# Kernel tuning notes

Measured on AMD Instinct MI355X. Metric: run time of the kernel, lower is better.

Reference implementation:

```python
"""Hybrid bidirectional encoder trunk: DEPTH layers, each = [adaLN-modulated RMSNorm -> parallel token mixers
(differential attention with ALiBi | bidirectional HGRN2 | bidirectional GLA) -> per-branch D_MODEL projections merged
by per-channel sigmoid gates -> output projection -> gated residual] then [adaLN-modulated RMSNorm -> squared-ReLU MLP
-> gated residual]; final RMSNorm.

Inputs:  x (BATCH, SEQ, D_MODEL) float32, c (BATCH, D_MODEL) float32 conditioning vector, plus stacked per-layer params.
Output:  (BATCH, SEQ, D_MODEL).
"""
import math
import jax, jax.numpy as jnp
from jax import lax
import numpy as np

D_MODEL = 1024
BATCH = 32
SEQ = 2048
DEPTH = 4

DA_HEADS = 4
DA_HEAD_DIM = 64
DA_V_DIM = 2 * DA_HEAD_DIM
DA_QK_WIDTH = DA_HEADS * 2 * DA_HEAD_DIM
DA_WIDTH = DA_HEADS * DA_V_DIM
Q_BLOCK = 128
HB_HEADS = 4
HB_HEAD_DIM = 64
HB_WIDTH = HB_HEADS * HB_HEAD_DIM
MAX_NEG_LOGIT = 80.0
GC_HEADS = 4
GC_KEY_DIM = 32
GC_VAL_DIM = 64
GC_KEY_WIDTH = GC_HEADS * GC_KEY_DIM
GC_WIDTH = GC_HEADS * GC_VAL_DIM
GC_GATE_RANK = 16
GC_GATE_NORMALIZER = 16.0
CHUNK = 64
N_BRANCH = 3
D_FF = 4 * D_MODEL
N_MOD = 6
EPS = 1e-6

IN_SIZES = (DA_QK_WIDTH, DA_QK_WIDTH, DA_WIDTH,
            HB_WIDTH, HB_WIDTH, HB_WIDTH, HB_WIDTH, HB_WIDTH,
            GC_KEY_WIDTH, GC_KEY_WIDTH, GC_WIDTH, GC_WIDTH,
            GC_GATE_RANK, GC_GATE_RANK,
            N_BRANCH * D_MODEL)
D_IN = (2 * DA_QK_WIDTH + DA_WIDTH + 5 * HB_WIDTH + 2 * GC_KEY_WIDTH + 2 * GC_WIDTH
        + 2 * GC_GATE_RANK + N_BRANCH * D_MODEL)


def rms_norm(x, g):
    xf = x.astype(jnp.float32)
    y = xf * lax.rsqrt(jnp.mean(xf * xf, axis=-1, keepdims=True) + EPS)
    return (y * g.astype(jnp.float32)).astype(x.dtype)


def split_cols(t, sizes):
    offs = np.cumsum(sizes)[:-1].tolist()
    return jnp.split(t, offs, axis=-1)


def to_heads(t, n_heads):
    b, s, w = t.shape
    return t.reshape(b, s, n_heads, w // n_heads).transpose(0, 2, 1, 3)


def from_heads(t):
    b, n, s, h = t.shape
    return t.transpose(0, 2, 1, 3).reshape(b, s, n * h)


def alibi_slopes(n):
    return jnp.array([2.0 ** (-8.0 * (i + 1) / n) for i in range(n)], dtype=jnp.float32)


def diff_attention(q, k, v, lam, slopes):
    """q, k: (B,H,2,S,d); v: (B,H,S,2d). Returns (softmax1 - lam*softmax2) @ v, (B,H,S,2d).
    Both maps carry the symmetric ALiBi penalty -m_h*|t-s|; queries are swept in Q_BLOCK blocks."""
    b, h, _, s, d = q.shape
    nb = s // Q_BLOCK
    scale = d ** -0.5
    q_blocks = jnp.moveaxis(q.reshape(b, h, 2, nb, Q_BLOCK, d), 3, 0)
    starts = jnp.arange(nb, dtype=jnp.int32) * Q_BLOCK
    key_pos = jnp.arange(s, dtype=jnp.int32)

    def one_block(args):
        qb, start = args
        scores = jnp.einsum('bhiqd,bhikd->bhiqk', qb, k).astype(jnp.float32) * scale
        q_pos = start + jnp.arange(Q_BLOCK, dtype=jnp.int32)
        dist = jnp.abs(q_pos[:, None] - key_pos[None, :]).astype(jnp.float32)
        scores = scores - slopes[:, None, None, None] * dist
        p = jax.nn.softmax(scores, axis=-1)
        w = p[:, :, 0] - lam * p[:, :, 1]
        return jnp.einsum('bhqk,bhkv->bhqv', w.astype(v.dtype), v)

    out = lax.map(one_block, (q_blocks, starts))
    return jnp.moveaxis(out, 0, 2).reshape(b, h, s, v.shape[-1])


def chunk_scan(q, k, v, log_a):
    """Gated linear recurrence S_t = diag(a_t) S_{t-1} + k_t v_t^T, o_t = S_t^T q_t, in chunkwise form.
    q, k, log_a: (B,H,S,dk); v: (B,H,S,dv). Returns (B,H,S,dv) float32."""
    b, h, s, dk = q.shape
    dv = v.shape[-1]
    nc = s // CHUNK

    def to_chunks(t):
        return jnp.moveaxis(t.astype(jnp.float32).reshape(b, h, nc, CHUNK, t.shape[-1]), 2, 0)

    causal_in_chunk = jnp.tril(jnp.ones((CHUNK, CHUNK), dtype=bool))[:, :, None]

    def step(state, inp):
        qc, kc, vc, ac = inp
        cum = jnp.cumsum(ac, axis=2)
        o_inter = jnp.einsum('bhtk,bhkv->bhtv', qc * jnp.exp(cum), state)
        diff = cum[:, :, :, None, :] - cum[:, :, None, :, :]
        decay = jnp.where(causal_in_chunk, jnp.exp(jnp.where(causal_in_chunk, diff, 0.0)), 0.0)
        scores = jnp.einsum('bhtk,bhsk,bhtsk->bhts', qc, kc, decay)
        o_intra = jnp.einsum('bhts,bhsv->bhtv', scores, vc)
        last = cum[:, :, -1:, :]
        new_state = jnp.exp(last[:, :, 0, :])[..., None] * state + jnp.einsum(
            'bhsk,bhsv->bhkv', kc * jnp.exp(last - cum), vc)
        return new_state, o_inter + o_intra

    state0 = jnp.zeros((b, h, dk, dv), jnp.float32)
    _, o = lax.scan(step, state0, (to_chunks(q), to_chunks(k), to_chunks(v), to_chunks(log_a)))
    return jnp.moveaxis(o, 0, 2).reshape(b, h, s, dv)


def bidir_scan(q, k_fwd, k_bwd, v, la_fwd, la_bwd):
    """Forward scan + backward scan (separate decays / keys per direction), summed."""
    flip = lambda t: jnp.flip(t, axis=2)
    fwd = chunk_scan(q, k_fwd, v, la_fwd)
    bwd = flip(chunk_scan(flip(q), flip(k_bwd), flip(v), flip(la_bwd)))
    return (fwd + bwd).astype(q.dtype)


def mixer_diff_attn(q_cols, k_cols, v_cols, lam_params, subln_g, layer_idx):
    b, s, _ = q_cols.shape

    def qk_heads(t):
        return t.reshape(b, s, DA_HEADS, 2, DA_HEAD_DIM).transpose(0, 2, 3, 1, 4)

    q = qk_heads(q_cols)
    k = qk_heads(k_cols)
    v = to_heads(v_cols, DA_HEADS)
    lam_init = 0.8 - 0.6 * math.exp(-0.3 * layer_idx)
    lp = lam_params.astype(jnp.float32)
    lam = jnp.exp(jnp.sum(lp[0] * lp[1])) - jnp.exp(jnp.sum(lp[2] * lp[3])) + lam_init
    o = diff_attention(q, k, v, lam, alibi_slopes(DA_HEADS))
    o = rms_norm(o, subln_g) * (1.0 - lam_init)
    return from_heads(o)


def mixer_hgrn2(q_cols, f_fwd_cols, f_bwd_cols, i_cols, g_cols, lower_bound, norm_g):
    """lower_bound: (2, HB_WIDTH) forget-gate lower bounds (fwd, bwd) for this layer."""
    q = jax.nn.silu(to_heads(q_cols, HB_HEADS)) * HB_HEAD_DIM ** -0.5
    v = to_heads(i_cols, HB_HEADS)

    def forget(cols, lb):
        z = to_heads(cols, HB_HEADS).astype(jnp.float32)
        lbh = lb.reshape(HB_HEADS, 1, HB_HEAD_DIM)
        log_f = jax.nn.log_sigmoid(z) + jnp.log1p(lbh * jnp.exp(jnp.minimum(-z, MAX_NEG_LOGIT)))
        k = (1.0 - lbh) * jax.nn.sigmoid(-z)
        return k, log_f

    k_f, la_f = forget(f_fwd_cols, lower_bound[0])
    k_b, la_b = forget(f_bwd_cols, lower_bound[1])
    o = rms_norm(bidir_scan(q, k_f, k_b, v, la_f, la_b), norm_g)
    return from_heads(o) * jax.nn.silu(g_cols)


def mixer_gla(q_cols, k_cols, v_cols, g_cols, lr_fwd, lr_bwd, gate_w2, gate_b, norm_g):
    q = to_heads(q_cols, GC_HEADS) * GC_KEY_DIM ** -0.5
    k = to_heads(k_cols, GC_HEADS)
    v = to_heads(v_cols, GC_HEADS)

    def log_decay(lr, w2, bias):
        z = (jnp.einsum('bsr,rk->bsk', lr, w2) + bias).astype(jnp.float32)
        return to_heads(jax.nn.log_sigmoid(z) / GC_GATE_NORMALIZER, GC_HEADS)

    la_f = log_decay(lr_fwd, gate_w2[0], gate_b[0])
    la_b = log_decay(lr_bwd, gate_w2[1], gate_b[1])
    o = rms_norm(bidir_scan(q, k, k, v, la_f, la_b), norm_g)
    return from_heads(o) * jax.nn.silu(g_cols)


def setup_inputs(seed: int = 0) -> dict:
    key = jax.random.key(seed)
    ks = jax.random.split(key, 21)
    nrm = lambda k, shape, scale: jax.random.normal(k, shape, jnp.float32) * scale
    gain = lambda k, shape: 1.0 + 0.05 * jax.random.normal(k, shape, jnp.float32)
    return {
        "x": nrm(ks[0], (BATCH, SEQ, D_MODEL), 1.0),
        "c": nrm(ks[1], (BATCH, D_MODEL), 1.0),
        "ada_w": nrm(ks[2], (DEPTH, D_MODEL, N_MOD * D_MODEL), 0.5 * D_MODEL ** -0.5),
        "ada_b": nrm(ks[3], (DEPTH, N_MOD * D_MODEL), 0.02),
        "norm_mix_g": gain(ks[4], (DEPTH, D_MODEL)),
        "norm_mlp_g": gain(ks[5], (DEPTH, D_MODEL)),
        "w_in": nrm(ks[6], (DEPTH, D_MODEL, D_IN), D_MODEL ** -0.5),
        "diff_lambda": nrm(ks[7], (DEPTH, 4, DA_HEAD_DIM), 0.1),
        "diff_subln_g": gain(ks[8], (DEPTH, DA_V_DIM)),
        "hgrn_lb_logits": nrm(ks[9], (DEPTH, 2, HB_WIDTH), 0.1),
        "hgrn_norm_g": gain(ks[10], (DEPTH, HB_HEAD_DIM)),
        "gla_gate_w2": nrm(ks[11], (DEPTH, 2, GC_GATE_RANK, GC_KEY_WIDTH), GC_GATE_RANK ** -0.5),
        "gla_gate_b": nrm(ks[12], (DEPTH, 2, GC_KEY_WIDTH), 0.1),
        "gla_norm_g": gain(ks[13], (DEPTH, GC_VAL_DIM)),
        "w_up_a": nrm(ks[14], (DEPTH, DA_WIDTH, D_MODEL), DA_WIDTH ** -0.5),
        "w_up_b": nrm(ks[15], (DEPTH, HB_WIDTH, D_MODEL), HB_WIDTH ** -0.5),
        "w_up_c": nrm(ks[16], (DEPTH, GC_WIDTH, D_MODEL), GC_WIDTH ** -0.5),
        "w_out": nrm(ks[17], (DEPTH, D_MODEL, D_MODEL), D_MODEL ** -0.5),
        "mlp_w1": nrm(ks[18], (DEPTH, D_MODEL, D_FF), D_MODEL ** -0.5),
        "mlp_w2": nrm(ks[19], (DEPTH, D_FF, D_MODEL), D_FF ** -0.5),
        "final_norm_g": gain(ks[20], (D_MODEL,)),
    }


def reference(x, c, ada_w, ada_b, norm_mix_g, norm_mlp_g, w_in, diff_lambda, diff_subln_g,
              hgrn_lb_logits, hgrn_norm_g, gla_gate_w2, gla_gate_b, gla_norm_g,
              w_up_a, w_up_b, w_up_c, w_out, mlp_w1, mlp_w2, final_norm_g):
    lb_w = jax.nn.softmax(hgrn_lb_logits.astype(jnp.float32), axis=0)
    lower_bounds = jnp.cumsum(lb_w, axis=0) - lb_w[0:1]
    cond = jax.nn.silu(c)
    for l in range(DEPTH):
        mod = cond @ ada_w[l] + ada_b[l]
        sh_m, sc_m, gt_m, sh_f, sc_f, gt_f = [t[:, None, :] for t in jnp.split(mod, N_MOD, axis=-1)]

        h = rms_norm(x, norm_mix_g[l]) * (1.0 + sc_m) + sh_m
        proj = jnp.einsum('bsd,de->bse', h, w_in[l])
        (a_q, a_k, a_v, b_q, b_ff, b_fb, b_i, b_g,
         c_q, c_k, c_v, c_g, c_lrf, c_lrb, gates) = split_cols(proj, IN_SIZES)
        o_a = mixer_diff_attn(a_q, a_k, a_v, diff_lambda[l], diff_subln_g[l], l)
        o_b = mixer_hgrn2(b_q, b_ff, b_fb, b_i, b_g, lower_bounds[l], hgrn_norm_g[l])
        o_c = mixer_gla(c_q, c_k, c_v, c_g, c_lrf, c_lrb, gla_gate_w2[l], gla_gate_b[l], gla_norm_g[l])
        g_a, g_b, g_c = jnp.split(jax.nn.sigmoid(gates), N_BRANCH, axis=-1)
        merged = g_a * (o_a @ w_up_a[l]) + g_b * (o_b @ w_up_b[l]) + g_c * (o_c @ w_up_c[l])
        x = x + gt_m * (merged @ w_out[l])

        h = rms_norm(x, norm_mlp_g[l]) * (1.0 + sc_f) + sh_f
        x = x + gt_f * (jnp.square(jax.nn.relu(h @ mlp_w1[l])) @ mlp_w2[l])
    return rms_norm(x, final_norm_g)
```

## Files before the change

kernel.hip:

```cpp
#include <hip/hip_runtime.h>
#include <hip/hip_cooperative_groups.h>
#include <cstdio>
#include <cstdint>
namespace cg = cooperative_groups;

#define LAS __attribute__((address_space(3)))
typedef unsigned short bf16_t;
typedef short bf16x8 __attribute__((ext_vector_type(8)));
typedef float f32x4 __attribute__((ext_vector_type(4)));
typedef float f32x2 __attribute__((ext_vector_type(2)));
typedef float f32x16 __attribute__((ext_vector_type(16)));
typedef unsigned u32x4 __attribute__((ext_vector_type(4)));
typedef short s16x4 __attribute__((ext_vector_type(4)));
typedef unsigned char uchar;

constexpr int D = 1024, SEQ = 2048, BATCH = 32, DEPTH = 4, DIN = 6688, LDP = 6912, DFF = 4096, NMOD = 6;
constexpr int GB = 16, TG = GB * SEQ, NGRP = BATCH / GB;
constexpr int CQ = 0, CK = 512, CV = 1024, BQ = 1536, BFF = 1792, BFB = 2048, BI = 2304, BG = 2560;
constexpr int GQ = 2816, GK = 2944, GV = 3072, GG = 3328, GLF = 3584, GLB = 3600, GATE = 3616;
constexpr float EPS = 1e-6f, LOG2E = 1.4426950408889634f;
constexpr float QSCALE = 0.125f * LOG2E;

constexpr size_t MiB = 1u << 20;
constexpr size_t WS_CTL = 0;
// ... 223 lines not shown
    if constexpr (!ALIGN_EPI) { if (wr == 0) PG8_BAR; }
    PG8_BAR;
#undef PG8_SA
#undef PG8_SB
#undef PG8_STAGE
#undef PG8_LDA
#undef PG8_LDB
#undef PG8_MMA
#undef PG8_WAIT_V
#undef PG8_WAIT_L
#undef PG8_BAR
#undef PG8_SCHED
}
}

__device__ __forceinline__ int crow(int r, int hi) { return (r & 3) + 8 * (r >> 2) + 4 * hi; }
__device__ __forceinline__ s16x4 vtr(const LAS uchar* p) { return __builtin_bit_cast(s16x4, __builtin_amdgcn_ds_read_tr16_b64_v4i16((LAS s16x4*)p)); }
__device__ __forceinline__ float xhalf_max(float m) { auto rr = __builtin_amdgcn_permlane32_swap(__builtin_bit_cast(unsigned, m), __builtin_bit_cast(unsigned, m), false, false); return fmaxf(__builtin_bit_cast(float, rr[0]), __builtin_bit_cast(float, rr[1])); }
__device__ __forceinline__ float xhalf_sum(float m) { auto rr = __builtin_amdgcn_permlane32_swap(__builtin_bit_cast(unsigned, m), __builtin_bit_cast(unsigned, m), false, false); return __builtin_bit_cast(float, rr[0]) + __builtin_bit_cast(float, rr[1]); }

__device__ __forceinline__ void glds16(const void* gsrc, unsigned lds_dst) { unsigned keep;
    asm volatile("s_mov_b32 %0, m0\n\ts_mov_b32 m0, %2\n\ts_nop 0\n\tglobal_load_lds_dwordx4 %1, off\n\ts_mov_b32 m0, %0" : "=&s"(keep) : "v"(gsrc), "s"(lds_dst) : "memory"); }
constexpr int ATT_SLOT = 32768, ATT_WSF = 98304;
__device__ __forceinline__ void attn_unit(LAS uchar* lds, const bf16_t* proj, bf16_t* ocat, int bl, int h, int qb, float lam, float laminit, const float* sg) {
    const int tid = tid_fresh(), lane = tid & 63, r32 = lane & 31, hi = lane >> 5;
    const int wave = __builtin_amdgcn_readfirstlane(tid >> 6), mi = wave >> 2, rb = wave & 3;
    const size_t rowbase = (size_t)bl * SEQ;
    const int q0 = qb * 128 + rb * 32;
    const float m2 = exp2f(-2.f * (float)(h + 1)) * LOG2E;
    bf16x8 qf[4];
    { const bf16_t* qp = proj + (rowbase + q0 + r32) * LDP + CQ + h * 128 + mi * 64 + hi * 8;
#pragma unroll
      for (int d0 = 0; d0 < 4; ++d0) qf[d0] = *(const bf16x8*)(qp + d0 * 16); }
    const bf16_t* ksrc0 = proj + (rowbase + lane) * LDP + CK + h * 128 + wave * 8;
    const bf16_t* ksrc1 = ksrc0 + 64;
    const bf16_t* vsrc0 = proj + (rowbase + 16 * (wave & 3) + (lane >> 2)) * LDP + CV + h * 128 + (wave >> 2) * 32 + (lane & 3) * 8;
    const bf16_t* vsrc1 = vsrc0 + 64;
    const unsigned lds0 = (unsigned)(uintptr_t)lds + (unsigned)wave * 1024u;
#define ATT_ISSUE(t, sb) do { const size_t go_ = (size_t)(t) * 64 * LDP; const unsigned d_ = (unsigned)__builtin_amdgcn_readfirstlane((int)(lds0 + (unsigned)(sb))); \
        glds16(ksrc0 + go_, d_); glds16(ksrc1 + go_, d_ + 8192u); glds16(vsrc0 + go_, d_ + 16384u); glds16(vsrc1 + go_, d_ + 24576u); } while (0)
    LAS float* wsf = (LAS float*)(lds + ATT_WSF) + wave * 64;
    f32x16 o[4];
#pragma unroll
    for (int d = 0; d < 4; ++d)
#pragma unroll
        for (int r = 0; r < 16; ++r) o[d][r] = 0.f;
    float mhat = 0.f;
    f32x16 ol;
#pragma unroll
    for (int r = 0; r < 16; ++r) ol[r] = 0.f;
    const bf16x8 ones = (bf16x8){0x3F80, 0x3F80, 0x3F80, 0x3F80, 0x3F80, 0x3F80, 0x3F80, 0x3F80};
    const int kfo = (mi * 8 + hi) * 1024 + r32 * 16;
    const int vfo = 16384 + ((lane >> 4) & 1) * 32 + (lane & 3) * 8 + (4 * hi + ((lane & 15) >> 2)) * 64;
    ATT_ISSUE(0, 0); ATT_ISSUE(1, ATT_SLOT);
    int slot_c = 0, slot_n = 2 * ATT_SLOT;
    for (int t = 0; t < SEQ / 64; ++t) {
        if (t + 1 < SEQ / 64) asm volatile("s_waitcnt vmcnt(4) lgkmcnt(0)" ::: "memory"); else asm volatile("s_waitcnt vmcnt(0) lgkmcnt(0)" ::: "memory");
        __builtin_amdgcn_s_barrier();
        asm volatile("" ::: "memory");
        if (t + 2 < SEQ / 64) ATT_ISSUE(t + 2, slot_n);
        const LAS uchar* sl = lds + slot_c;
        { const int nx = slot_c + ATT_SLOT; slot_n = slot_c; slot_c = (nx == 3 * ATT_SLOT) ? 0 : nx; }
        const float dq = (float)(q0 + r32 - 64 * t - 4 * hi);
        f32x16 p0, p1;
#pragma unroll
        for (int r = 0; r < 16; ++r) { const float kc = (float)((r & 3) + 8 * (r >> 2));
            p0[r] = __builtin_fmaf(-m2, __builtin_fabsf(dq - kc), -mhat); p1[r] = __builtin_fmaf(-m2, __builtin_fabsf(dq - kc - 32.f), -mhat); }
#pragma unroll
        for (int d0 = 0; d0 < 4; ++d0) {
            const bf16x8 a0 = *(const LAS bf16x8*)(sl + kfo + d0 * 2048), a1 = *(const LAS bf16x8*)(sl + kfo + d0 * 2048 + 512);
            p0 = __builtin_amdgcn_mfma_f32_32x32x16_bf16(a0, qf[d0], p0, 0, 0, 0);
            p1 = __builtin_amdgcn_mfma_f32_32x32x16_bf16(a1, qf[d0], p1, 0, 0, 0); }
        float rm = fmaxf(p0[0], p1[0]);
#pragma unroll
        for (int r = 1; r < 16; ++r) rm = fmaxf(rm, fmaxf(p0[r], p1[r]));
        rm = xhalf_max(rm);
        const bool first = (t == 0);
        if (first || __any(rm > 8.f)) {
            const float dl = first ? rm : fmaxf(rm, 0.f);
            mhat += dl;
#pragma unroll
            for (int r = 0; r < 16; ++r) { p0[r] -= dl; p1[r] -= dl; }
            if (!first) {
                const float f = __builtin_amdgcn_exp2f(-dl);
                if (hi == 0) wsf[r32] = f;
                float fr_[16];
#pragma unroll
                for (int r = 0; r < 16; ++r) fr_[r] = wsf[crow(r, hi)];
#pragma unroll
                for (int d = 0; d < 4; ++d)
#pragma unroll
                    for (int r = 0; r < 16; ++r) o[d][r] *= fr_[r];
#pragma unroll
                for (int r = 0; r < 16; ++r) ol[r] *= fr_[r];
            }
        }
#pragma unroll
        for (int r = 0; r < 16; ++r) { p0[r] = __builtin_amdgcn_exp2f(p0[r]); p1[r] = __builtin_amdgcn_exp2f(p1[r]); }
        u32x4 pw[4];
#pragma unroll
        for (int j = 0; j < 4; ++j) { pw[0][j] = cvt_pk_bf16(p0[2 * j], p0[2 * j + 1]); pw[1][j] = cvt_pk_bf16(p0[8 + 2 * j], p0[8 + 2 * j + 1]);
                                      pw[2][j] = cvt_pk_bf16(p1[2 * j], p1[2 * j + 1]); pw[3][j] = cvt_pk_bf16(p1[8 + 2 * j], p1[8 + 2 * j + 1]); }
#pragma unroll
        for (int d = 0; d < 4; ++d)
#pragma unroll
            for (int ks = 0; ks < 4; ++ks) {
                const s16x4 lo = vtr(sl + vfo + d * 4096 + ks * 1024), hh = vtr(sl + vfo + d * 4096 + ks * 1024 + 512);
                const bf16x8 vf = (bf16x8){lo[0], lo[1], lo[2], lo[3], hh[0], hh[1], hh[2], hh[3]};
                o[d] = __builtin_amdgcn_mfma_f32_32x32x16_bf16(__builtin_bit_cast(bf16x8, pw[ks]), vf, o[d], 0, 0, 0); }
#pragma unroll
        for (int ks = 0; ks < 4; ++ks) ol = __builtin_amdgcn_mfma_f32_32x32x16_bf16(__builtin_bit_cast(bf16x8, pw[ks]), ones, ol, 0, 0, 0);
    }
#undef ATT_ISSUE
    float fr_[16];
#pragma unroll
    for (int r = 0; r < 16; ++r) fr_[r] = (mi == 0 ? 1.f : lam) / ol[r];
    __syncthreads();
    LAS float* X = (LAS float*)lds + rb * 4096;
    if (mi == 1) {
#pragma unroll
        for (int d = 0; d < 4; ++d)
#pragma unroll
            for (int r = 0; r < 16; ++r) X[(d * 16 + r) * 64 + lane] = o[d][r] * fr_[r];
    }
    __syncthreads();
    if (mi == 0) {
        float ss[16];
#pragma unroll
        for (int r = 0; r < 16; ++r) ss[r] = 0.f;
#pragma unroll
        for (int d = 0; d < 4; ++d)
#pragma unroll
            for (int r = 0; r < 16; ++r) { const float v = o[d][r] * fr_[r] - X[(d * 16 + r) * 64 + lane]; o[d][r] = v; ss[r] += v * v; }
#pragma unroll
        for (int r = 0; r < 16; ++r) {
#pragma unroll
            for (int s = 1; s < 32; s <<= 1) ss[r] += __shfl_xor(ss[r], s);
            ss[r] = rsqrtf(ss[r] * (1.f / 128.f) + EPS) * (1.f - laminit); }
        float gv[4];
#pragma unroll
        for (int d = 0; d < 4; ++d) gv[d] = sg[d * 32 + r32];
#pragma unroll
        for (int r = 0; r < 16; ++r) { bf16_t* op = ocat + (rowbase + q0 + crow(r, hi)) * D + h * 128 + r32;
#pragma unroll
            for (int d = 0; d < 4; ++d) op[d * 32] = (bf16_t)f2bf(o[d][r] * ss[r] * gv[d]); }
    }
    __syncthreads();
}

template <int DK, bool HG>
__device__ __forceinline__ void scan_item(LAS uchar* lds, const bf16_t* proj, float* oraw0, float* oraw1, bf16_t* ocat, unsigned* done, int bl, int h, int dir, const float* lb  ,
                                          const float* normg  , const float* w2  , const float* gbias  ) {
    constexpr int KPW = DK / 8, TB = 32, NS = TB / 16, NR = TB / 8, GS = 4;
    LAS float* sA = (LAS float*)lds;
    LAS float* sK = sA + TB * DK;
    LAS float* sQ = sK + TB * DK;
    LAS float* sV = sQ + TB * DK;
    LAS float* sP = sV + TB * 64;
    const int tid = tid_fresh(), lane = tid & 63, wave = __builtin_amdgcn_readfirstlane(tid >> 6);
    const int ps = tid >> 5, pi = tid & 31;
    const size_t rowbase = (size_t)bl * SEQ;
    float* oraw = dir == 0 ? oraw0 : oraw1;
    __syncthreads();
    {
        float lb0 = 0.f, lb1 = 0.f, w2c[16], bias = 0.f;
        if (HG) { lb0 = lb[dir * 256 + h * 64 + pi]; lb1 = lb[dir * 256 + h * 64 + pi + 32]; }
        else {
#pragma unroll
            for (int r = 0; r < 16; ++r) w2c[r] = w2[(dir * 16 + r) * 128 + h * 32 + pi];
            bias = gbias[dir * 128 + h * 32 + pi]; }
        f32x2 S[KPW / 2];
#pragma unroll
        for (int j = 0; j < KPW / 2; ++j) S[j] = (f32x2){0.f, 0.f};
        bf16_t rz0[NS], rz1[NS], rq0[NS], rq1[NS], rv0[NS], rv1[NS], rk0[NS]; u32x4 rl0[NS], rl1[NS];
#pragma unroll
        for (int i = 0; i < NS; ++i) { rz0[i] = rz1[i] = rq0[i] = rq1[i] = rv0[i] = rv1[i] = rk0[i] = 0; rl0[i] = rl1[i] = (u32x4){0, 0, 0, 0}; }
#define SCAN_LOAD(blk) do { _Pragma("unroll") for (int i_ = 0; i_ < NS; ++i_) { const int st_ = (blk) * TB + ps + 16 * i_; const int tok_ = dir == 0 ? st_ : 2047 - st_; const bf16_t* pr_ = proj + (rowbase + tok_) * LDP; \
        if (HG) { const int zc_ = (dir == 0 ? BFF : BFB) + h * 64 + pi; rz0[i_] = pr_[zc_]; rz1[i_] = pr_[zc_ + 32]; rq0[i_] = pr_[BQ + h * 64 + pi]; rq1[i_] = pr_[BQ + h * 64 + pi + 32]; rv0[i_] = pr_[BI + h * 64 + pi]; rv1[i_] = pr_[BI + h * 64 + pi + 32]; } \
        else { const u32x4* lp_ = (const u32x4*)(pr_ + (dir == 0 ? GLF : GLB)); rl0[i_] = lp_[0]; rl1[i_] = lp_[1]; rk0[i_] = pr_[GK + h * 32 + pi]; rq0[i_] = pr_[GQ + h * 32 + pi]; rv0[i_] = pr_[GV + h * 64 + pi]; rv1[i_] = pr_[GV + h * 64 + pi + 32]; } } } while (0)
        SCAN_LOAD(0);
        for (int blk = 0; blk < SEQ / TB; ++blk) {
#pragma unroll
            for (int i = 0; i < NS; ++i) {
                const int st = ps + 16 * i;
                if (HG) {
                    const float z0 = bf2f(rz0[i]), z1 = bf2f(rz1[i]);
                    const float s0 = __builtin_amdgcn_rcpf(1.f + __expf(-z0)), s1 = __builtin_amdgcn_rcpf(1.f + __expf(-z1));
                    sA[st * 64 + pi] = s0 * (1.f + lb0 * __expf(fminf(-z0, 80.f))); sA[st * 64 + pi + 32] = s1 * (1.f + lb1 * __expf(fminf(-z1, 80.f)));
                    sK[st * 64 + pi] = (1.f - lb0) * __builtin_amdgcn_rcpf(1.f + __expf(z0)); sK[st * 64 + pi + 32] = (1.f - lb1) * __builtin_amdgcn_rcpf(1.f + __expf(z1));
                    const float q0 = bf2f(rq0[i]), q1 = bf2f(rq1[i]);
                    sQ[st * 64 + pi] = q0 * __builtin_amdgcn_rcpf(1.f + __expf(-q0)) * 0.125f; sQ[st * 64 + pi + 32] = q1 * __builtin_amdgcn_rcpf(1.f + __expf(-q1)) * 0.125f;
                } else {
                    float z = bias;
#pragma unroll
                    for (int j = 0; j < 4; ++j) { z += bflo(rl0[i][j]) * w2c[2 * j] + bfhi(rl0[i][j]) * w2c[2 * j + 1]; z += bflo(rl1[i][j]) * w2c[8 + 2 * j] + bfhi(rl1[i][j]) * w2c[8 + 2 * j + 1]; }
                    const float ls = fminf(z, 0.f) - __logf(1.f + __expf(-fabsf(z)));
                    sA[st * 32 + pi] = __expf(ls * (1.f / 16.f));
                    sK[st * 32 + pi] = bf2f(rk0[i]);
                    sQ[st * 32 + pi] = bf2f(rq0[i]) * 0.17677669529663687f;
                }
                sV[st * 64 + pi] = bf2f(rv0[i]); sV[st * 64 + pi + 32] = bf2f(rv1[i]);
            }
            __syncthreads();
            if (blk + 1 < SEQ / TB) SCAN_LOAD(blk + 1);
            for (int s0_ = 0; s0_ < TB; s0_ += GS) {
                float vv[GS]; f32x4 a4[GS][KPW / 4], k4[GS][KPW / 4], q4[GS][KPW / 4];
#pragma unroll
                for (int g = 0; g < GS; ++g) { const int s = s0_ + g; vv[g] = sV[s * 64 + lane];
#pragma unroll
                    for (int j4 = 0; j4 < KPW / 4; ++j4) { a4[g][j4] = *(const LAS f32x4*)(sA + s * DK + wave * KPW + j4 * 4); k4[g][j4] = *(const LAS f32x4*)(sK + s * DK + wave * KPW + j4 * 4); q4[g][j4] = *(const LAS f32x4*)(sQ + s * DK + wave * KPW + j4 * 4); } }
                float po[GS];
#pragma unroll
                for (int g = 0; g < GS; ++g) {
                    f32x2 op = (f32x2){0.f, 0.f};
#pragma unroll
                    for (int j4 = 0; j4 < KPW / 4; ++j4) {
                        const f32x2 kv0 = (f32x2){k4[g][j4][0], k4[g][j4][1]} * vv[g], kv1 = (f32x2){k4[g][j4][2], k4[g][j4][3]} * vv[g];
                        S[2 * j4] = __builtin_elementwise_fma((f32x2){a4[g][j4][0], a4[g][j4][1]}, S[2 * j4], kv0);
                        S[2 * j4 + 1] = __builtin_elementwise_fma((f32x2){a4[g][j4][2], a4[g][j4][3]}, S[2 * j4 + 1], kv1);
                        op = __builtin_elementwise_fma((f32x2){q4[g][j4][0], q4[g][j4][1]}, S[2 * j4], op);
                        op = __builtin_elementwise_fma((f32x2){q4[g][j4][2], q4[g][j4][3]}, S[2 * j4 + 1], op); }
                    po[g] = op[0] + op[1]; }
#pragma unroll
                for (int g = 0; g < GS; ++g) sP[((s0_ + g) * 8 + wave) * 64 + lane] = po[g];
            }
            __syncthreads();
#pragma unroll
            for (int j2 = 0; j2 < NR; ++j2) {
                const int s = wave + 8 * j2; const int tok = dir == 0 ? blk * TB + s : 2047 - (blk * TB + s);
                float sum = 0.f;
#pragma unroll
                for (int w = 0; w < 8; ++w) sum += sP[(s * 8 + w) * 64 + lane];
                oraw[(rowbase + tok) * 512 + (HG ? 0 : 256) + h * 64 + lane] = sum;
            }
        }
#undef SCAN_LOAD
    }
    asm volatile("s_waitcnt vmcnt(0)" ::: "memory");
    __syncthreads();
    LAS unsigned* flg = (LAS unsigned*)(lds + 147456 - 128);
    if (tid == 0) { __builtin_amdgcn_fence(__ATOMIC_RELEASE, "agent"); asm volatile("s_waitcnt vmcnt(0)" ::: "memory");
        const unsigned old = __hip_atomic_fetch_add(done, 1u, __ATOMIC_RELAXED, __HIP_MEMORY_SCOPE_AGENT);
        __builtin_amdgcn_fence(__ATOMIC_ACQUIRE, "agent"); asm volatile("s_waitcnt vmcnt(0)" ::: "memory");
        flg[0] = old; }
    __syncthreads();
    if (flg[0] == 1u) {
        if (lane == 0 && tid != 0) { __builtin_amdgcn_fence(__ATOMIC_ACQUIRE, "agent"); asm volatile("s_waitcnt vmcnt(0)" ::: "memory"); }
        __syncthreads();
        const float ng = normg[lane];
        for (int t = wave; t < SEQ; t += 8) {
            const size_t o = (rowbase + t) * 512 + (HG ? 0 : 256) + h * 64 + lane;
            const float tot = __hip_atomic_load(oraw0 + o, __ATOMIC_RELAXED, __HIP_MEMORY_SCOPE_AGENT) + __hip_atomic_load(oraw1 + o, __ATOMIC_RELAXED, __HIP_MEMORY_SCOPE_AGENT);
            const float ssq = wave_sum(tot * tot);
            const float gvv = bf2f(proj[(rowbase + t) * LDP + (HG ? BG : GG) + h * 64 + lane]);
            const float outv = tot * rsqrtf(ssq * (1.f / 64.f) + EPS) * ng * (gvv * __builtin_amdgcn_rcpf(1.f + __expf(-gvv)));
            ocat[(rowbase + t) * D + (HG ? 512 : 768) + h * 64 + lane] = (bf16_t)f2bf(outv);
        }
    }
    __syncthreads();
}

__device__ __forceinline__ void norm_rows_mod(const float* src, bf16_t* dst, const float* g, const float* modl  , int grow0, int shoff, int scoff) {
    const int tid = tid_fresh(), lane = tid & 63, gw = blockIdx.x * 8 + __builtin_amdgcn_readfirstlane(tid >> 6), NGW = gridDim.x * 8;
    for (int m = gw; m < TG; m += NGW) {
        const int b = (grow0 + m) >> 11;
        const f32x4* xr = (const f32x4*)(src + (size_t)m * D) + lane;
        const f32x4* gr = (const f32x4*)g + lane; const f32x4* sh = (const f32x4*)(modl + (size_t)b * (NMOD * D) + shoff) + lane; const f32x4* sc = (const f32x4*)(modl + (size_t)b * (NMOD * D) + scoff) + lane;
        f32x4 v[4]; float s = 0.f;
#pragma unroll
        for (int j = 0; j < 4; ++j) { v[j] = xr[64 * j]; s += (v[j].x * v[j].x + v[j].y * v[j].y) + (v[j].z * v[j].z + v[j].w * v[j].w); }
        const float r = rsqrtf(wave_sum(s) * (1.f / D) + EPS);
        unsigned long long* o8 = (unsigned long long*)(dst + (size_t)m * D) + lane;
#pragma unroll
        for (int j = 0; j < 4; ++j) { const f32x4 y = v[j] * r * gr[64 * j] * (1.f + sc[64 * j]) + sh[64 * j];
            o8[64 * j] = (unsigned long long)pk2(y.x, y.y) | ((unsigned long long)pk2(y.z, y.w) << 32); }
    }
}
__device__ __forceinline__ void norm_rows_final(float* x, const float* g) {
    const int tid = tid_fresh(), lane = tid & 63, gw = blockIdx.x * 8 + __builtin_amdgcn_readfirstlane(tid >> 6), NGW = gridDim.x * 8;
    for (int m = gw; m < TG; m += NGW) {
        f32x4* xr = (f32x4*)(x + (size_t)m * D) + lane; const f32x4* gr = (const f32x4*)g + lane;
        f32x4 v[4]; float s = 0.f;
#pragma unroll
        for (int j = 0; j < 4; ++j) { v[j] = xr[64 * j]; s += (v[j].x * v[j].x + v[j].y * v[j].y) + (v[j].z * v[j].z + v[j].w * v[j].w); }
        const float r = rsqrtf(wave_sum(s) * (1.f / D) + EPS);
#pragma unroll
        for (int j = 0; j < 4; ++j) xr[64 * j] = v[j] * r * gr[64 * j];
    }
}

__device__ __forceinline__ void transpose_item(const float* W, int ldw, bf16_t* WT, int ldt, int row_off, int k_off, LAS float* scr, int kb, int nb, int lane) {
    const int k0 = 64 * kb, n0 = 32 * nb;
#pragma unroll 8
    for (int i = 0; i < 32; ++i) { const int kk = 2 * i + (lane >> 5); scr[kk * 33 + (lane & 31)] = W[(size_t)(k0 + kk) * ldw + n0 + (lane & 31)]; }
    asm volatile("s_waitcnt lgkmcnt(0)" ::: "memory");
    const int c = lane & 7;
#pragma unroll
    for (int j = 0; j < 4; ++j) { const int n = (lane >> 3) + 8 * j; const LAS float* s = scr + (8 * c) * 33 + n;
        u32x4 o; o.x = pk2(s[0 * 33], s[1 * 33]); o.y = pk2(s[2 * 33], s[3 * 33]); o.z = pk2(s[4 * 33], s[5 * 33]); o.w = pk2(s[6 * 33], s[7 * 33]);
        *(u32x4*)(WT + (size_t)(row_off + n0 + n) * ldt + k_off + k0 + 8 * c) = o; }
    asm volatile("s_waitcnt lgkmcnt(0)" ::: "memory");
}

struct Args { const void* p[24]; };
enum { P_X = 0, P_C, P_ADAW, P_ADAB, P_NMIXG, P_NMLPG, P_WIN, P_DLAM, P_DSUBG, P_HLB, P_HNG, P_GW2, P_GB, P_GNG, P_WUA, P_WUB, P_WUC, P_WOUT, P_W1, P_W2, P_FNG, P_OUT, P_WS };
typedef const unsigned long long __attribute__((address_space(4)))* kargp_t;
__device__ __forceinline__ const void* karg(int i) { kargp_t kp = (kargp_t)__builtin_amdgcn_kernarg_segment_ptr(); asm volatile("" : "+s"(kp));
    const unsigned long long v = kp[i]; const __attribute__((address_space(1))) void* g = (const __attribute__((address_space(1))) void*)v; return (const void*)g; }
#define GRID_SYNC() do { asm volatile("s_waitcnt vmcnt(0) lgkmcnt(0)" ::: "memory"); __syncthreads(); grid.sync(); \
    if (threadIdx.x < 64) { __builtin_amdgcn_fence(__ATOMIC_ACQUIRE, "agent"); asm volatile("s_waitcnt vmcnt(0)" ::: "memory"); } __syncthreads(); } while (0)
#define KF(i) ((const float*)karg(i))
#define KWS() ((uchar*)karg(P_WS))

__global__ void __launch_bounds__(512, 2) fwd_megakernel(Args a_unused) {
    extern __shared__ __attribute__((aligned(16))) uchar lds_raw[];
    LAS uchar* lds = (LAS uchar*)lds_raw;
    cg::grid_group grid = cg::this_grid();
    {
    const int tid = tid_fresh(), lane = tid & 63, wave = __builtin_amdgcn_readfirstlane(tid >> 6);

    if (blockIdx.x == 0) {
        unsigned* ctl = (unsigned*)(KWS() + WS_CTL); float* ctlf = (float*)ctl;
        for (int i = tid; i < 1024; i += 512) { ctl[i] = 0u; ctl[40960 + i] = 0u; }
        if (tid < 4) {
            const float* lp = KF(P_DLAM) + tid * 256; float s1 = 0.f, s2 = 0.f;
            for (int d = 0; d < 64; ++d) { s1 += lp[d] * lp[64 + d]; s2 += lp[128 + d] * lp[192 + d]; }
            const float li = 0.8f - 0.6f * expf(-0.3f * (float)tid);
            ctlf[1024 + tid] = expf(s1) - expf(s2) + li; ctlf[1028 + tid] = li;
        }
        {
            const float* lg = KF(P_HLB); const int j = tid;
            float v[4], mx = -1e30f;
#pragma unroll
            for (int l = 0; l < 4; ++l) { v[l] = lg[l * 512 + j]; mx = fmaxf(mx, v[l]); }
            float den = 0.f;
#pragma unroll
            for (int l = 0; l < 4; ++l) { v[l] = expf(v[l] - mx); den += v[l]; }
            float cum = 0.f; const float w0 = v[0] / den;
#pragma unroll
            for (int l = 0; l < 4; ++l) { cum += v[l] / den; ctlf[2048 + l * 512 + j] = cum - w0; }
        }
        {
            float* pv = ctlf + 8192;
            const float* s0 = KF(P_NMIXG); for (int i = tid; i < 4096; i += 512) pv[i] = s0[i];
            const float* s1 = KF(P_NMLPG); for (int i = tid; i < 4096; i += 512) pv[4096 + i] = s1[i];
            const float* s2 = KF(P_DSUBG); for (int i = tid; i < 512; i += 512) pv[8192 + i] = s2[i];
            const float* s3 = KF(P_HNG); for (int i = tid; i < 256; i += 512) pv[8704 + i] = s3[i];
            const float* s4 = KF(P_GW2); for (int i = tid; i < 16384; i += 512) pv[8960 + i] = s4[i];
            const float* s5 = KF(P_GB); for (int i = tid; i < 1024; i += 512) pv[25344 + i] = s5[i];
            const float* s6 = KF(P_GNG); for (int i = tid; i < 256; i += 512) pv[26368 + i] = s6[i];
            const float* s7 = KF(P_FNG); for (int i = tid; i < 1024; i += 512) pv[26624 + i] = s7[i];
        }
    }
#ifndef NO_MOD
    {
        LAS float* cond = (LAS float*)lds; LAS float* red = (LAS float*)(lds + 131072);
        float* mod = (float*)(KWS() + WS_MOD);
        const float* cin = KF(P_C); const float* adaw = KF(P_ADAW); const float* adab = KF(P_ADAB);
        bool loaded = false;
        for (int it = blockIdx.x; it < 4 * 96; it += gridDim.x) {
            if (!loaded) { for (int i = tid; i < 32 * 1024; i += 512) { const float cv = cin[i]; cond[i] = cv / (1.f + __expf(-cv)); } loaded = true; __syncthreads(); }
            const int l = it / 96, n0 = (it % 96) * 64;
            const float* W = adaw + (size_t)l * D * (NMOD * D) + n0 + lane;
            float acc[32];
#pragma unroll
            for (int b = 0; b < 32; ++b) acc[b] = 0.f;
            for (int k4 = 0; k4 < 32; ++k4) {
                const int k = wave * 128 + k4 * 4;
                const float w0 = W[(size_t)k * (NMOD * D)], w1 = W[(size_t)(k + 1) * (NMOD * D)], w2v = W[(size_t)(k + 2) * (NMOD * D)], w3 = W[(size_t)(k + 3) * (NMOD * D)];
#pragma unroll
                for (int b = 0; b < 32; ++b) { const f32x4 c4 = *(const LAS f32x4*)(cond + b * 1024 + k); acc[b] += c4.x * w0 + c4.y * w1 + c4.z * w2v + c4.w * w3; }
            }
#pragma unroll
            for (int rd = 0; rd < 4; ++rd) {
                __syncthreads();
#pragma unroll
                for (int bb = 0; bb < 8; ++bb) red[(wave * 8 + bb) * 64 + lane] = acc[rd * 8 + bb];
                __syncthreads();
                float s = 0.f;
#pragma unroll
                for (int w = 0; w < 8; ++w) s += red[(w * 8 + wave) * 64 + lane];
                const int b = rd * 8 + wave;
                mod[((size_t)l * 32 + b) * (NMOD * D) + n0 + lane] = s + adab[l * (NMOD * D) + n0 + lane];
            }
        }
        __syncthreads();
    }
#endif
#ifndef NO_WT
    {
        LAS float* scr = (LAS float*)(lds + wave * 8704);
        const int gw = blockIdx.x * 8 + wave, NGW = gridDim.x * 8;
        uchar* ws = KWS();
        bf16_t* win_t = (bf16_t*)(ws + WS_WIN); bf16_t* wup_t = (bf16_t*)(ws + WS_WUP); bf16_t* wout_t = (bf16_t*)(ws + WS_WOUT);
        bf16_t* w1_t = (bf16_t*)(ws + WS_W1); bf16_t* w2_t = (bf16_t*)(ws + WS_W2);
        constexpr int I_IN = 16 * 209, I_UA = 8 * 32, I_UB = 4 * 32, I_UC = 4 * 32, I_O = 16 * 32, I_1 = 16 * 128, I_2 = 64 * 32;
        constexpr int I_L = I_IN + I_UA + I_UB + I_UC + I_O + I_1 + I_2;
        for (int it = gw; it < 4 * I_L; it += NGW) {
            const int l = it / I_L; int r = it % I_L;
            if (r < I_IN) { transpose_item(KF(P_WIN) + (size_t)l * D * DIN, DIN, win_t + (size_t)l * LDP * D, D, 0, 0, scr, r / 209, r % 209, lane); continue; } r -= I_IN;
            if (r < I_UA) { transpose_item(KF(P_WUA) + (size_t)l * 512 * D, D, wup_t + (size_t)l * D * D, D, 0, 0, scr, r / 32, r % 32, lane); continue; } r -= I_UA;
            if (r < I_UB) { transpose_item(KF(P_WUB) + (size_t)l * 256 * D, D, wup_t + (size_t)l * D * D, D, 0, 512, scr, r / 32, r % 32, lane); continue; } r -= I_UB;
            if (r < I_UC) { transpose_item(KF(P_WUC) + (size_t)l * 256 * D, D, wup_t + (size_t)l * D * D, D, 0, 768, scr, r / 32, r % 32, lane); continue; } r -= I_UC;
            if (r < I_O) { transpose_item(KF(P_WOUT) + (size_t)l * D * D, D, wout_t + (size_t)l * D * D, D, 0, 0, scr, r / 32, r % 32, lane); continue; } r -= I_O;
            if (r < I_1) { transpose_item(KF(P_W1) + (size_t)l * D * DFF, DFF, w1_t + (size_t)l * DFF * D, D, 0, 0, scr, r / 128, r % 128, lane); continue; } r -= I_1;
            transpose_item(KF(P_W2) + (size_t)l * DFF * D, D, w2_t + (size_t)l * D * DFF, DFF, 0, 0, scr, r / 32, r % 32, lane);
        }
        for (int i = blockIdx.x * 512 + tid; i < 4 * 28672; i += gridDim.x * 512) { const int l = i / 28672, r = i % 28672;
            *(u32x4*)(win_t + (size_t)l * LDP * D + (size_t)DIN * D + (size_t)r * 8) = (u32x4){0u, 0u, 0u, 0u}; }
    }
#endif
    }
    GRID_SYNC();

    for (int grp = 0; grp < NGRP; ++grp) {
        for (int l = 0; l < DEPTH; ++l) {
            {
                uchar* ws = KWS(); const float* pv = (const float*)(ws + WS_CTL) + 8192;
                const float* src = (l == 0 ? KF(P_X) : (const float*)karg(P_OUT)) + (size_t)grp * TG * D;
                norm_rows_mod(src, (bf16_t*)(ws + WS_HB), pv + l * D, (const float*)(ws + WS_MOD) + (size_t)l * 32 * (NMOD * D), grp * TG, 0, D);
            }
            GRID_SYNC();
            { uchar* ws = KWS(); pg8::Gemm g{(const bf16_t*)(ws + WS_HB), (const bf16_t*)(ws + WS_WIN) + (size_t)l * LDP * D, D}; pg8::Order S; S.init(TG, LDP, D, gridDim.x, blockIdx.x, 1); pg8::EpiProj E{(bf16_t*)(ws + WS_PROJ)};
#ifndef NO_EPIPROJ
              pg8::gemm_phase<pg8::EpiProj>(lds, g, S, E);
#endif
            }
            GRID_SYNC();
            {
                uchar* ws = KWS(); const float* ctlf = (const float*)(ws + WS_CTL); const float* pv = ctlf + 8192;
                const int xq = blockIdx.x & 7; unsigned* ctr = (unsigned*)(ws + WS_CTL) + ((grp * DEPTH + l) * 8 + xq) * 4;
                const float lam = ctlf[1024 + l], laminit = ctlf[1028 + l];
                const bf16_t* PROJ = (const bf16_t*)(ws + WS_PROJ); bf16_t* OCAT = (bf16_t*)(ws + WS_OCAT); float* OFWD = (float*)(ws + WS_OFWD);
                LAS int* itm = (LAS int*)(lds + 147456 - 64);
                const int tid = tid_fresh();
                for (;;) {
                    __syncthreads();
                    if (tid == 0) itm[0] = (int)atomicAdd(ctr, 1u);
                    __syncthreads();
                    const int it = itm[0];
                    constexpr int NPQ = GB * 4 / 8;
                    if (it >= 4 * NPQ + NPQ * 16) break;
                    float* OBWD = (float*)(ws + WS_OBWD);
                    if (it < 2 * NPQ) { const int p = (it >> 1) * 8 + xq; unsigned* dn = (unsigned*)(ws + WS_CTL) + 40960 + (((grp * DEPTH + l) * GB * 4 + p) * 2);
                        scan_item<64, true>(lds, PROJ, OFWD, OBWD, OCAT, dn, p >> 2, p & 3, it & 1, ctlf + 2048 + l * 512, pv + 8704 + l * 64, nullptr, nullptr);
                    } else if (it < 4 * NPQ) { const int i2 = it - 2 * NPQ; const int p = (i2 >> 1) * 8 + xq; unsigned* dn = (unsigned*)(ws + WS_CTL) + 40960 + (((grp * DEPTH + l) * GB * 4 + p) * 2 + 1);
                        scan_item<32, false>(lds, PROJ, OFWD, OBWD, OCAT, dn, p >> 2, p & 3, i2 & 1, nullptr, pv + 26368 + l * 64, pv + 8960 + l * 4096, pv + 25344 + l * 256);
                    } else { const int u = it - 4 * NPQ, p = (u >> 4) * 8 + xq;
                        attn_unit(lds, PROJ, OCAT, p >> 2, p & 3, u & 15, lam, laminit, pv + 8192 + l * 128);
                    }
                }
            }
            GRID_SYNC();
            { uchar* ws = KWS(); pg8::Gemm g{(const bf16_t*)(ws + WS_OCAT), (const bf16_t*)(ws + WS_WUP) + (size_t)l * D * D, D}; pg8::Order S; S.init(TG, D, D, gridDim.x, blockIdx.x, 3); pg8::EpiMerge E{(const bf16_t*)(ws + WS_PROJ), (bf16_t*)(ws + WS_HB)};
#ifndef NO_EPIMERGE
              pg8::gemm_phase<pg8::EpiMerge>(lds, g, S, E);
#endif
            }
            GRID_SYNC();
            { uchar* ws = KWS(); pg8::Gemm g{(const bf16_t*)(ws + WS_HB), (const bf16_t*)(ws + WS_WOUT) + (size_t)l * D * D, D}; pg8::Order S; S.init(TG, D, D, gridDim.x, blockIdx.x, 1);
              float* xg = (float*)karg(P_OUT) + (size_t)grp * TG * D;
              pg8::EpiRes E{l == 0 ? KF(P_X) + (size_t)grp * TG * D : xg, xg, (const float*)(ws + WS_MOD) + ((size_t)l * 32 + grp * GB) * (NMOD * D) + 2 * D};
#ifndef NO_EPIRES
              pg8::gemm_phase<pg8::EpiRes>(lds, g, S, E);
#endif
            }
            GRID_SYNC();
            {
                uchar* ws = KWS(); const float* pv = (const float*)(ws + WS_CTL) + 8192;
                norm_rows_mod((const float*)karg(P_OUT) + (size_t)grp * TG * D, (bf16_t*)(ws + WS_HB), pv + 4096 + l * D, (const float*)(ws + WS_MOD) + (size_t)l * 32 * (NMOD * D), grp * TG, 3 * D, 4 * D);
            }
            GRID_SYNC();
            { uchar* ws = KWS(); pg8::Gemm g{(const bf16_t*)(ws + WS_HB), (const bf16_t*)(ws + WS_W1) + (size_t)l * DFF * D, D}; pg8::Order S; S.init(TG, DFF, D, gridDim.x, blockIdx.x, 1); pg8::EpiRelu2 E{(bf16_t*)(ws + WS_U)};
#ifndef NO_EPIRELU2
              pg8::gemm_phase<pg8::EpiRelu2>(lds, g, S, E);
#endif
            }
            GRID_SYNC();
            { uchar* ws = KWS(); pg8::Gemm g{(const bf16_t*)(ws + WS_U), (const bf16_t*)(ws + WS_W2) + (size_t)l * D * DFF, DFF}; pg8::Order S; S.init(TG, D, DFF, gridDim.x, blockIdx.x, 1);
              float* xg = (float*)karg(P_OUT) + (size_t)grp * TG * D;
              pg8::EpiRes E{xg, xg, (const float*)(ws + WS_MOD) + ((size_t)l * 32 + grp * GB) * (NMOD * D) + 5 * D};
#ifndef NO_EPIRES
              pg8::gemm_phase<pg8::EpiRes>(lds, g, S, E);
#endif
            }
            GRID_SYNC();
        }
        norm_rows_final((float*)karg(P_OUT) + (size_t)grp * TG * D, (const float*)(KWS() + WS_CTL) + 8192 + 26624);
    }
}

extern "C" void kernel_launch(void* const* d_in, const int* in_sizes, int n_in, void* d_out, int out_size, void* d_ws, size_t ws_size, hipStream_t stream) {
    static int grid = 0;
    if (grid == 0) {
        if (n_in != 21 || ws_size < WS_END) { fprintf(stderr, "kernel_launch: unexpected n_in %d / ws %zu\n", n_in, ws_size); grid = -1; return; }
        int dev = 0, cus = 0, per_cu = 0;
        if (hipGetDevice(&dev) != hipSuccess || hipDeviceGetAttribute(&cus, hipDeviceAttributeMultiprocessorCount, dev) != hipSuccess) { grid = -1; return; }
        if (hipFuncSetAttribute((const void*)fwd_megakernel, hipFuncAttributeMaxDynamicSharedMemorySize, LDS_BYTES) != hipSuccess) { fprintf(stderr, "kernel_launch: hipFuncSetAttribute failed\n"); grid = -1; return; }
        if (hipOccupancyMaxActiveBlocksPerMultiprocessor(&per_cu, (const void*)fwd_megakernel, 512, LDS_BYTES) != hipSuccess || per_cu < 1) { fprintf(stderr, "kernel_launch: occupancy query says %d\n", per_cu); per_cu = 1; }
        (void)hipGetLastError();
        grid = cus;
    }
    if (grid < 0) return;
    Args a{};
    for (int i = 0; i < 21; ++i) a.p[i] = d_in[i];
    a.p[21] = d_out; a.p[22] = d_ws; a.p[23] = nullptr;
    void* args[] = {&a};
    hipError_t e = hipLaunchCooperativeKernel((void*)fwd_megakernel, dim3(grid), dim3(512), args, LDS_BYTES, stream);
    if (e != hipSuccess) fprintf(stderr, "kernel_launch: cooperative launch failed: %s (grid %d)\n", hipGetErrorString(e), grid);
}
```

Baseline: 17.98 ms.

## Replace cooperative grid sync with hierarchical per-XCD atomic barrier

Swaps the cooperative-groups grid.sync between phases for a custom two-level barrier. Blocks first arrive on a per-XCD counter, then one leader per XCD arrives on a top-level counter, and per-XCD generation words release the waiters. The aim is to cut the contention and latency of the single global barrier that runs 32 times across layers and groups. The barrier relies on hardware XCC-id register reads, spin loops with timeout escapes and manual fences, which adds risk of memory-ordering bugs or silent early exit on timeout.

Result: faster. 16.81 ms (-6.5%).

```diff
diff --git a/kernel.hip b/kernel.hip
--- a/kernel.hip
+++ b/kernel.hip
@@ -549,6 +549,78 @@
     asm volatile("s_waitcnt lgkmcnt(0)" ::: "memory");
 }
 
+#define XB_TMO      128
+#define XB_XCNT(j)  (256  + 64 * (j))
+#define XB_XSUB(j)  (1280 + 64 * (j))
+#define XB_XGEN(j)  (2304 + 64 * (j))
+#define XB_TOP      3328
+#define XB_TOPGEN   3392
+#define XCD_BAR_WORDS 3456
+#define XB_SPIN_CAP (1u << 18)
+
+__device__ __forceinline__ unsigned xb_ld(unsigned* p)              { return __hip_atomic_load(p, __ATOMIC_RELAXED, __HIP_MEMORY_SCOPE_AGENT); }
+__device__ __forceinline__ unsigned xb_add(unsigned* p, unsigned v) { return __hip_atomic_fetch_add(p, v, __ATOMIC_RELAXED, __HIP_MEMORY_SCOPE_AGENT); }
+__device__ __forceinline__ unsigned xb_xcc_id() { return (unsigned)__builtin_amdgcn_s_getreg((3 << 11) | 20) & 0xFu; }
+#define XB_SPIN(cond, bar) do { unsigned _sp = 0; while (cond) { __builtin_amdgcn_s_sleep(1); \
+    if ((++_sp & 255u) == 0u) { if (xb_ld(&(bar)[XB_TMO])) break; if (_sp > XB_SPIN_CAP) { atomicAdd(&(bar)[XB_TMO], 1u); break; } } } } while (0)
+
+struct XcdBarrier {
+    unsigned* bar; unsigned x;
+    volatile LAS unsigned* st;
+};
+
+__device__ __forceinline__ XcdBarrier xcd_barrier_post(unsigned* bar, volatile LAS unsigned* st) {
+    XcdBarrier b; b.bar = bar; b.x = xb_xcc_id(); b.st = st;
+    if (threadIdx.x == 0) (void)xb_add(&bar[XB_XCNT(b.x)], 1u);
+    return b;
+}
+__device__ __forceinline__ void xcd_barrier_complete(unsigned* bar, unsigned x, unsigned& nloc, unsigned& nx) {
+    const unsigned G = gridDim.x * gridDim.y * gridDim.z;
+    unsigned sum, cnt, mine, sp = 0u;
+    for (;;) {
+        sum = 0u; cnt = 0u; mine = 0u;
+#pragma unroll
+        for (unsigned j = 0; j < 16; ++j) { const unsigned c = xb_ld(&bar[XB_XCNT(j)]); sum += c; cnt += (c > 0u) ? 1u : 0u; mine = (j == x) ? c : mine; }
+        if (sum == G) break;
+        __builtin_amdgcn_s_sleep(1);
+        if ((++sp & 255u) == 0u) { if (xb_ld(&bar[XB_TMO])) break; if (sp > XB_SPIN_CAP) { atomicAdd(&bar[XB_TMO], 1u); break; } }
+    }
+    nloc = mine > 0u ? mine : 1u; nx = cnt > 0u ? cnt : 1u;
+}
+
+__device__ __forceinline__ void xcd_barrier(const XcdBarrier& b) {
+    asm volatile("s_waitcnt vmcnt(0)" ::: "memory");
+    __syncthreads();
+    if (threadIdx.x == 0) {
+        unsigned* bar = b.bar;
+        __builtin_amdgcn_s_waitcnt(0);
+        unsigned nloc = b.st[0], nx = b.st[1];
+        if (nloc == 0u) { xcd_barrier_complete(bar, b.x, nloc, nx); b.st[0] = nloc; b.st[1] = nx; }
+        const unsigned old = xb_add(&bar[XB_XSUB(b.x)], 1u);
+        const unsigned gen = old / nloc;
+        if (old + 1u == (gen + 1u) * nloc) {
+            __builtin_amdgcn_fence(__ATOMIC_RELEASE, "agent");
+            asm volatile("s_waitcnt vmcnt(0)" ::: "memory");
+            const unsigned og = xb_add(&bar[XB_TOP], 1u);
+            const unsigned tg = og / nx;
+            if (og + 1u == (tg + 1u) * nx) xb_add(&bar[XB_TOPGEN], 1u);
+            else XB_SPIN(xb_ld(&bar[XB_TOPGEN]) == tg, bar);
+            __builtin_amdgcn_fence(__ATOMIC_ACQUIRE, "agent");
+            xb_add(&bar[XB_XGEN(b.x)], 1u);
+            asm volatile("s_waitcnt vmcnt(0)" ::: "memory");
+        } else {
+            XB_SPIN(xb_ld(&bar[XB_XGEN(b.x)]) == gen, bar);
+            __builtin_amdgcn_fence(__ATOMIC_ACQUIRE, "agent");
+            asm volatile("s_waitcnt vmcnt(0)" ::: "memory");
+        }
+    }
+    __syncthreads();
+}
+
+
+constexpr int CW_XBAR = 45056;
+#define XSYNC() do { XcdBarrier xb_; xb_.bar = (unsigned*)(KWS() + WS_CTL) + CW_XBAR; xb_.x = xb_xcc_id(); xb_.st = (volatile LAS unsigned*)(lds + 147456 - 256); xcd_barrier(xb_); } while (0)
+
 struct Args { const void* p[24]; };
 enum { P_X = 0, P_C, P_ADAW, P_ADAB, P_NMIXG, P_NMLPG, P_WIN, P_DLAM, P_DSUBG, P_HLB, P_HNG, P_GW2, P_GB, P_GNG, P_WUA, P_WUB, P_WUC, P_WOUT, P_W1, P_W2, P_FNG, P_OUT, P_WS };
 typedef const unsigned long long __attribute__((address_space(4)))* kargp_t;
@@ -569,6 +641,7 @@
     if (blockIdx.x == 0) {
         unsigned* ctl = (unsigned*)(KWS() + WS_CTL); float* ctlf = (float*)ctl;
         for (int i = tid; i < 1024; i += 512) { ctl[i] = 0u; ctl[40960 + i] = 0u; }
+        for (int i = tid; i < XCD_BAR_WORDS; i += 512) ctl[CW_XBAR + i] = 0u;
         if (tid < 4) {
             const float* lp = KF(P_DLAM) + tid * 256; float s1 = 0.f, s2 = 0.f;
             for (int d = 0; d < 64; ++d) { s1 += lp[d] * lp[64 + d]; s2 += lp[128 + d] * lp[192 + d]; }
@@ -659,6 +732,8 @@
 #endif
     }
     GRID_SYNC();
+    if (threadIdx.x < 2) ((LAS unsigned*)(lds + 147456 - 256))[threadIdx.x] = 0u;
+    (void)xcd_barrier_post((unsigned*)(KWS() + WS_CTL) + CW_XBAR, (volatile LAS unsigned*)(lds + 147456 - 256));
 
     for (int grp = 0; grp < NGRP; ++grp) {
         for (int l = 0; l < DEPTH; ++l) {
@@ -667,13 +742,13 @@
                 const float* src = (l == 0 ? KF(P_X) : (const float*)karg(P_OUT)) + (size_t)grp * TG * D;
                 norm_rows_mod(src, (bf16_t*)(ws + WS_HB), pv + l * D, (const float*)(ws + WS_MOD) + (size_t)l * 32 * (NMOD * D), grp * TG, 0, D);
             }
-            GRID_SYNC();
+            XSYNC();
             { uchar* ws = KWS(); pg8::Gemm g{(const bf16_t*)(ws + WS_HB), (const bf16_t*)(ws + WS_WIN) + (size_t)l * LDP * D, D}; pg8::Order S; S.init(TG, LDP, D, gridDim.x, blockIdx.x, 1); pg8::EpiProj E{(bf16_t*)(ws + WS_PROJ)};
 #ifndef NO_EPIPROJ
               pg8::gemm_phase<pg8::EpiProj>(lds, g, S, E);
 #endif
             }
-            GRID_SYNC();
+            XSYNC();
             {
                 uchar* ws = KWS(); const float* ctlf = (const float*)(ws + WS_CTL); const float* pv = ctlf + 8192;
                 const int xq = blockIdx.x & 7; unsigned* ctr = (unsigned*)(ws + WS_CTL) + ((grp * DEPTH + l) * 8 + xq) * 4;
@@ -698,13 +773,13 @@
                     }
                 }
             }
-            GRID_SYNC();
+            XSYNC();
             { uchar* ws = KWS(); pg8::Gemm g{(const bf16_t*)(ws + WS_OCAT), (const bf16_t*)(ws + WS_WUP) + (size_t)l * D * D, D}; pg8::Order S; S.init(TG, D, D, gridDim.x, blockIdx.x, 3); pg8::EpiMerge E{(const bf16_t*)(ws + WS_PROJ), (bf16_t*)(ws + WS_HB)};
 #ifndef NO_EPIMERGE
               pg8::gemm_phase<pg8::EpiMerge>(lds, g, S, E);
 #endif
             }
-            GRID_SYNC();
+            XSYNC();
             { uchar* ws = KWS(); pg8::Gemm g{(const bf16_t*)(ws + WS_HB), (const bf16_t*)(ws + WS_WOUT) + (size_t)l * D * D, D}; pg8::Order S; S.init(TG, D, D, gridDim.x, blockIdx.x, 1);
               float* xg = (float*)karg(P_OUT) + (size_t)grp * TG * D;
               pg8::EpiRes E{l == 0 ? KF(P_X) + (size_t)grp * TG * D : xg, xg, (const float*)(ws + WS_MOD) + ((size_t)l * 32 + grp * GB) * (NMOD * D) + 2 * D};
@@ -712,18 +787,18 @@
               pg8::gemm_phase<pg8::EpiRes>(lds, g, S, E);
 #endif
             }
-            GRID_SYNC();
+            XSYNC();
             {
                 uchar* ws = KWS(); const float* pv = (const float*)(ws + WS_CTL) + 8192;
                 norm_rows_mod((const float*)karg(P_OUT) + (size_t)grp * TG * D, (bf16_t*)(ws + WS_HB), pv + 4096 + l * D, (const float*)(ws + WS_MOD) + (size_t)l * 32 * (NMOD * D), grp * TG, 3 * D, 4 * D);
             }
-            GRID_SYNC();
+            XSYNC();
             { uchar* ws = KWS(); pg8::Gemm g{(const bf16_t*)(ws + WS_HB), (const bf16_t*)(ws + WS_W1) + (size_t)l * DFF * D, D}; pg8::Order S; S.init(TG, DFF, D, gridDim.x, blockIdx.x, 1); pg8::EpiRelu2 E{(bf16_t*)(ws + WS_U)};
 #ifndef NO_EPIRELU2
               pg8::gemm_phase<pg8::EpiRelu2>(lds, g, S, E);
 #endif
             }
-            GRID_SYNC();
+            XSYNC();
             { uchar* ws = KWS(); pg8::Gemm g{(const bf16_t*)(ws + WS_U), (const bf16_t*)(ws + WS_W2) + (size_t)l * D * DFF, DFF}; pg8::Order S; S.init(TG, D, DFF, gridDim.x, blockIdx.x, 1);
               float* xg = (float*)karg(P_OUT) + (size_t)grp * TG * D;
               pg8::EpiRes E{xg, xg, (const float*)(ws + WS_MOD) + ((size_t)l * 32 + grp * GB) * (NMOD * D) + 5 * D};
@@ -731,7 +806,7 @@
               pg8::gemm_phase<pg8::EpiRes>(lds, g, S, E);
 #endif
             }
-            GRID_SYNC();
+            XSYNC();
         }
         norm_rows_final((float*)karg(P_OUT) + (size_t)grp * TG * D, (const float*)(KWS() + WS_CTL) + 8192 + 26624);
     }
```
